# Optimization experiments

Hardware: AMD Instinct MI355X
Metric: run time of the kernel (lower is better)

## Reference

```python
"""Hybrid decoder layer with parallel head groups (Hymba-style integration).

One layer: RMSNorm -> a single combined input projection whose columns are split between
(A) a gated DeltaNet head group (short causal conv on q/k/v, per-head decay, chunked delta rule)
and (B) a forgetting-attention (FoX) head group (softmax attention plus a cumulative log-forget-gate
bias, swept in 128-query blocks). Both groups read the same normalised input. Their outputs are
concatenated over heads into a single output projection and added to the residual. This is followed
by RMSNorm -> SwiGLU FFN -> residual add, then a sigmoid-gated per-layer input embedding added to the
residual, and a final RMSNorm.

Inputs:  x (BATCH, SEQ, D_MODEL) float32, p (DEPTH, BATCH, SEQ, 256) float32, plus weights.
Output:  (BATCH, SEQ, D_MODEL)
"""
import jax, jax.numpy as jnp
from jax import lax
import numpy as np

D_MODEL = 1024
BATCH = 8
SEQ = 2048
DEPTH = 1

PLE_DIM = 256
MIX_WIDTH = D_MODEL
GDN_WIDTH = D_MODEL // 2
GDN_HEAD_DIM = 128
GDN_HEADS = GDN_WIDTH // GDN_HEAD_DIM
FOX_WIDTH = MIX_WIDTH - GDN_WIDTH
FOX_HEAD_DIM = 64
FOX_HEADS = FOX_WIDTH // FOX_HEAD_DIM
CONV_WIDTH = 4
CHUNK = 64
Q_BLOCK = 128
D_FF = -(-8 * D_MODEL // (3 * 256)) * 256
EPS = 1e-6

IN_SIZES = [3 * GDN_WIDTH, GDN_WIDTH, GDN_HEADS, GDN_HEADS, 3 * FOX_WIDTH, FOX_HEADS]
D_IN = sum(IN_SIZES)
IN_SPLITS = [sum(IN_SIZES[:i + 1]) for i in range(len(IN_SIZES) - 1)]


def rmsnorm(x, w):
    xf = x.astype(jnp.float32)
    y = xf * lax.rsqrt(jnp.mean(xf * xf, axis=-1, keepdims=True) + EPS)
    return (y * w.astype(jnp.float32)).astype(x.dtype)


def l2norm(x):
    return x * lax.rsqrt(jnp.sum(x * x, axis=-1, keepdims=True) + EPS)


def causal_depthwise_conv(x, w):
    c = x.shape[-1]
    return lax.conv_general_dilated(
        x, w.astype(x.dtype)[:, None, :], window_strides=(1,),
        padding=[(CONV_WIDTH - 1, 0)], dimension_numbers=('NWC', 'WIO', 'NWC'),
        feature_group_count=c)


def gated_delta_rule(q, k, v, g, beta):
    '''Chunked gated delta rule. q,k (B,S,H,dk), v (B,S,H,dv), g log-decay (B,S,H), beta (B,S,H).
    S_t = exp(g_t) (I - beta_t k_t k_t^T) S_{t-1} + beta_t k_t v_t^T ;  o_t = S_t^T q_t.'''
    b, s, h, dk = q.shape
    dv = v.shape[-1]
    n = s // CHUNK

    def chunk(t):
        return jnp.moveaxis(t.reshape((b, n, CHUNK, h) + t.shape[3:]), 3, 2)

    q = chunk(q * (dk ** -0.5))
    k, v, g, beta = chunk(k), chunk(v), chunk(g), chunk(beta)
    gc = jnp.cumsum(g, axis=-1)
    lower = jnp.tril(jnp.ones((CHUNK, CHUNK), bool))
    strict = jnp.tril(jnp.ones((CHUNK, CHUNK), bool), -1)
    diff = gc[..., :, None] - gc[..., None, :]
    decay = jnp.where(lower, jnp.exp(jnp.where(lower, diff, 0.0)), 0.0)
    kb = k * beta[..., None]
    vb = v * beta[..., None]
    kk = jnp.einsum('bnhid,bnhjd->bnhij', kb, k) * decay
    a_mat = jnp.where(strict, kk, 0.0) + jnp.eye(CHUNK, dtype=kk.dtype)
    rhs = jnp.concatenate([vb, kb * jnp.exp(gc)[..., None]], axis=-1)
    sol = lax.linalg.triangular_solve(a_mat, rhs, left_side=True, lower=True, unit_diagonal=True)
    u, w = sol[..., :dv], sol[..., dv:]
    qk = jnp.where(lower, jnp.einsum('bnhid,bnhjd->bnhij', q, k) * decay, 0.0)

    def step(state, xs):
        q_c, k_c, u_c, w_c, gc_c, qk_c = xs
        v_new = u_c - jnp.einsum('bhcd,bhde->bhce', w_c, state)
        o = (jnp.einsum('bhcd,bhde->bhce', q_c * jnp.exp(gc_c)[..., None], state)
             + jnp.einsum('bhij,bhje->bhie', qk_c, v_new))
        g_last = gc_c[..., -1]
        k_dec = k_c * jnp.exp(g_last[..., None] - gc_c)[..., None]
        state = state * jnp.exp(g_last)[..., None, None] + jnp.einsum('bhcd,bhce->bhde', k_dec, v_new)
        return state, o

    xs = tuple(jnp.moveaxis(t, 1, 0) for t in (q, k, u, w, gc, qk))
    state0 = jnp.zeros((b, h, dk, dv), jnp.float32)
    _, o = lax.scan(step, state0, xs)
    o = jnp.moveaxis(jnp.moveaxis(o, 0, 1), 2, 3)
    return o.reshape(b, s, h, dv)


def forgetting_attention(q, k, v, log_f):
    '''FoX: softmax(q.k/sqrt(d) + c_t - c_s) over s<=t, c = cumsum(log f). q,k,v (B,S,H,d), log_f (B,S,H).'''
    b, s, h, d = q.shape
    scale = d ** -0.5
    c = jnp.cumsum(log_f.astype(jnp.float32), axis=1).transpose(0, 2, 1)
    q, k, v = (t.transpose(0, 2, 1, 3) for t in (q, k, v))
    outs = []
    for blk in range(s // Q_BLOCK):
        q0, q1 = blk * Q_BLOCK, (blk + 1) * Q_BLOCK
        logits = jnp.einsum('bhqd,bhkd->bhqk', q[:, :, q0:q1], k[:, :, :q1],
                            preferred_element_type=jnp.float32) * scale
        logits = logits + c[:, :, q0:q1, None] - c[:, :, None, :q1]
        causal = jnp.arange(q0, q1)[:, None] >= jnp.arange(q1)[None, :]
        logits = jnp.where(causal, logits, -jnp.inf)
        prob = jax.nn.softmax(logits, axis=-1)
        outs.append(jnp.einsum('bhqk,bhkd->bhqd', prob.astype(v.dtype), v[:, :, :q1]))
    o = jnp.concatenate(outs, axis=2)
    return o.transpose(0, 2, 1, 3)


def setup_inputs(seed: int = 0) -> dict:
    key = jax.random.key(seed)
    ks = jax.random.split(key, 20)
    f32 = jnp.float32
    nrm = lambda k, shape, s: jax.random.normal(k, shape, f32) * s
    gain = lambda k, shape: 1.0 + 0.1 * jax.random.normal(k, shape, f32)
    dt = jnp.exp(jax.random.uniform(ks[5], (DEPTH, GDN_HEADS), f32) * (np.log(0.1) - np.log(0.001)) + np.log(0.001))
    dt_bias = dt + jnp.log(-jnp.expm1(-dt))
    return {
        'x': nrm(ks[0], (BATCH, SEQ, D_MODEL), 1.0),
        'p': nrm(ks[1], (DEPTH, BATCH, SEQ, PLE_DIM), 1.0),
        'attn_norm_w': gain(ks[2], (DEPTH, D_MODEL)),
        'w_in': nrm(ks[3], (DEPTH, D_MODEL, D_IN), D_MODEL ** -0.5),
        'conv_w': nrm(ks[4], (DEPTH, CONV_WIDTH, 3 * GDN_WIDTH), CONV_WIDTH ** -0.5),
        'a_log': jnp.log(jax.random.uniform(ks[6], (DEPTH, GDN_HEADS), f32, 1.0, 16.0)),
        'dt_bias': dt_bias,
        'gdn_norm_w': gain(ks[7], (DEPTH, GDN_HEAD_DIM)),
        'fox_f_bias': 3.0 + 0.5 * jax.random.normal(ks[8], (DEPTH, FOX_HEADS), f32),
        'w_out': nrm(ks[9], (DEPTH, MIX_WIDTH, D_MODEL), MIX_WIDTH ** -0.5),
        'ffn_norm_w': gain(ks[10], (DEPTH, D_MODEL)),
        'w_gate_up': nrm(ks[11], (DEPTH, D_MODEL, 2 * D_FF), D_MODEL ** -0.5),
        'w_down': nrm(ks[12], (DEPTH, D_FF, D_MODEL), D_FF ** -0.5),
        'ple_norm_w': gain(ks[13], (DEPTH, D_MODEL)),
        'w_ple_gate': nrm(ks[14], (DEPTH, D_MODEL, D_MODEL), D_MODEL ** -0.5),
        'w_ple_proj': nrm(ks[15], (DEPTH, PLE_DIM, D_MODEL), PLE_DIM ** -0.5),
        'final_norm_w': gain(ks[16], (D_MODEL,)),
    }


def reference(x, p, attn_norm_w, w_in, conv_w, a_log, dt_bias, gdn_norm_w, fox_f_bias, w_out,
              ffn_norm_w, w_gate_up, w_down, ple_norm_w, w_ple_gate, w_ple_proj, final_norm_w):
    b, s, _ = x.shape
    f32 = jnp.float32
    h = x
    for i in range(DEPTH):
        xn = rmsnorm(h, attn_norm_w[i])
        proj = xn @ w_in[i]
        g_qkv, g_z, g_a, g_b, f_qkv, f_f = jnp.split(proj, IN_SPLITS, axis=-1)

        g_qkv = jax.nn.silu(causal_depthwise_conv(g_qkv, conv_w[i])).astype(f32)
        gq, gk, gv = jnp.split(g_qkv.reshape(b, s, 3 * GDN_HEADS, GDN_HEAD_DIM), 3, axis=2)
        gq, gk = l2norm(gq), l2norm(gk)
        beta = jax.nn.sigmoid(g_b.astype(f32))
        g_decay = -jnp.exp(a_log[i].astype(f32)) * jax.nn.softplus(g_a.astype(f32) + dt_bias[i].astype(f32))
        o_g = gated_delta_rule(gq, gk, gv, g_decay, beta)
        o_g = o_g * lax.rsqrt(jnp.mean(o_g * o_g, axis=-1, keepdims=True) + EPS) * gdn_norm_w[i].astype(f32)
        o_g = o_g * jax.nn.silu(g_z.astype(f32)).reshape(b, s, GDN_HEADS, GDN_HEAD_DIM)
        o_g = o_g.reshape(b, s, GDN_WIDTH).astype(h.dtype)

        fq, fk, fv = jnp.split(f_qkv.reshape(b, s, 3 * FOX_HEADS, FOX_HEAD_DIM), 3, axis=2)
        log_f = jax.nn.log_sigmoid(f_f.astype(f32) + fox_f_bias[i].astype(f32))
        o_f = forgetting_attention(fq, fk, fv, log_f).reshape(b, s, FOX_WIDTH).astype(h.dtype)

        h = h + jnp.concatenate([o_g, o_f], axis=-1) @ w_out[i]

        hn = rmsnorm(h, ffn_norm_w[i])
        gate, up = jnp.split(hn @ w_gate_up[i], 2, axis=-1)
        h = h + (jax.nn.silu(gate) * up) @ w_down[i]

        ple_gate = jax.nn.sigmoid(rmsnorm(h, ple_norm_w[i]) @ w_ple_gate[i])
        h = h + ple_gate * (p[i] @ w_ple_proj[i])
    return rmsnorm(h, final_norm_w)
```

## Files before the change

### kernel.hip

```cpp
#include <hip/hip_runtime.h>
#include <hip/hip_cooperative_groups.h>
#include <cstdio>
#include <cstdint>
namespace cg = cooperative_groups;

typedef unsigned short u16;
typedef __attribute__((ext_vector_type(8))) short bf16x8;
typedef __attribute__((ext_vector_type(4))) float f32x4;

#define NTOK 16384
#define SEQ 2048
#define DM 1024
#define DFF 2816
#define PROJW 3072
#define NIN_PAD 3712
#define EPSV 1e-6f
#define NPHASE 12
#define SMEM_MAIN 71680

struct P {
  const float *x, *p, *attn_norm_w, *w_in, *conv_w, *a_log, *dt_bias, *gdn_norm_w, *fox_f_bias, *w_out,
      *ffn_norm_w, *w_gate_up, *w_down, *ple_norm_w, *w_ple_gate, *w_ple_proj, *final_norm_w;
  float* h;
  u16 *wt_in, *wt_out, *wt_gu, *wt_down, *wt_pg, *wt_pp;
  u16 *actA;
  u16 *pb;
  u16 *proj;
  u16 *vt;
  float *gates;
  float *cf;
  u16 *gM, *gC;
  u16 *gQ, *gO;
  u16 *gS;
  float *gdl;
  unsigned *counters;
  unsigned *bar;
};

typedef __attribute__((ext_vector_type(2))) float f32x2_t;
typedef __attribute__((ext_vector_type(2))) __bf16 bf16x2_t;
__device__ __forceinline__ u16 f2bf(float f) { return __builtin_bit_cast(u16, (__bf16)f); }
__device__ __forceinline__ float bf2f(u16 h) { return __uint_as_float(((unsigned)h) << 16); }
__device__ __forceinline__ unsigned pack2(float a, float b) {
  f32x2_t f = {a, b};
  return __builtin_bit_cast(unsigned, __builtin_convertvector(f, bf16x2_t));
}
__device__ __forceinline__ float siluf(float v) { return v / (1.f + __expf(-v)); }
__device__ __forceinline__ float sigmoidf_(float v) { return 1.f / (1.f + __expf(-v)); }
__device__ __forceinline__ f32x4 mfma16(bf16x8 a, bf16x8 b, f32x4 c) {
  return __builtin_amdgcn_mfma_f32_16x16x32_bf16(a, b, c, 0, 0, 0);
}
#define LDS_FENCE() asm volatile("s_waitcnt lgkmcnt(0)" ::: "memory")

__device__ __forceinline__ int colmap(int kind, int nn) {
  if (kind == 0) {
    if (nn < 2048) return nn;
    if (nn < 3584) return nn + 8;
    if (nn < 3588) return 2048 + (nn - 3584);
    if (nn < 3592) return 2052 + (nn - 3588);
    if (nn < 3600) return nn;
    return -1;
  } else if (kind == 2) {
    int i = nn >> 7, wc = (nn >> 6) & 1, u = (nn >> 5) & 1, j = nn & 31;
    return u * DFF + 64 * i + 32 * wc + j;
  }
  return nn;
}

__device__ void transpose_item(const float* __restrict__ src, int ldsrc, u16* __restrict__ dst, int K,
                               int kt, int nt, int kind, float* tile) {
  int tid = threadIdx.x;
  asm volatile("" : "+v"(tid));
  const int c = tid & 63, r0 = tid >> 6;
  const int ncol = colmap(kind, nt * 64 + c);
#pragma unroll 4
  for (int i = 0; i < 16; i++) {
    int r = r0 + 4 * i;
    float v = (ncol >= 0) ? src[(size_t)(kt * 64 + r) * ldsrc + ncol] : 0.f;
    tile[r * 65 + c] = v;
  }
  __syncthreads();
#pragma unroll 4
  for (int i = 0; i < 16; i++) {
    int rn = r0 + 4 * i;
    dst[(size_t)(nt * 64 + rn) * K + kt * 64 + c] = f2bf(tile[c * 65 + rn]);
  }
  __syncthreads();
}

__device__ __forceinline__ void rmsnorm_row(const float* src, const float* __restrict__ w,
                                            u16* dstb, float* dstf, int row) {
  const int lane = threadIdx.x & 63;
  float4 v[4];
  float ss = 0.f;
#pragma unroll
  for (int i = 0; i < 4; i++) {
    v[i] = *(const float4*)&src[(size_t)row * DM + i * 256 + lane * 4];
    ss += v[i].x * v[i].x + v[i].y * v[i].y + v[i].z * v[i].z + v[i].w * v[i].w;
  }
#pragma unroll
  for (int off = 32; off >= 1; off >>= 1) ss += __shfl_xor(ss, off);
  const float r = rsqrtf(ss * (1.f / DM) + EPSV);
#pragma unroll
  for (int i = 0; i < 4; i++) {
    const int col = i * 256 + lane * 4;
    float4 wv = *(const float4*)&w[col];
    float y0 = v[i].x * r * wv.x, y1 = v[i].y * r * wv.y, y2 = v[i].z * r * wv.z, y3 = v[i].w * r * wv.w;
    if (dstb) {
      uint2 o; o.x = pack2(y0, y1); o.y = pack2(y2, y3);
      *(uint2*)&dstb[(size_t)row * DM + col] = o;
    } else {
      *(float4*)&dstf[(size_t)row * DM + col] = make_float4(y0, y1, y2, y3);
    }
  }
}

__device__ void phase_prep(const P& p, unsigned char* smem) {
  float* tile = (float*)smem;
  if (blockIdx.x == 0 && threadIdx.x < 16) p.counters[threadIdx.x] = 0u;
  for (int it = blockIdx.x; it < 16 * 58; it += gridDim.x) transpose_item(p.w_in, 3600, p.wt_in, 1024, it % 16, it / 16, 0, tile);
  const int wave = threadIdx.x >> 6, lane = threadIdx.x & 63;
  for (int rb = blockIdx.x; rb < NTOK / 4; rb += gridDim.x) {
    const int row = rb * 4 + wave;
    rmsnorm_row(p.x, p.attn_norm_w, p.actA, nullptr, row);
    float4 pv = *(const float4*)&p.p[(size_t)row * 256 + lane * 4];
    uint2 o; o.x = pack2(pv.x, pv.y); o.y = pack2(pv.z, pv.w);
    *(uint2*)&p.pb[(size_t)row * 256 + lane * 4] = o;
  }
}

__device__ void phase_rmsnorm(const float* src, const float* w, u16* dstb, float* dstf) {
  const int wave = threadIdx.x >> 6;
  for (int rb = blockIdx.x; rb < NTOK / 4; rb += gridDim.x) rmsnorm_row(src, w, dstb, dstf, rb * 4 + wave);
}

#define GK 64
struct GemmSmem { u16 a[2][128 * GK]; u16 b[2][128 * GK]; };

__device__ __forceinline__ void gemm_tile(const u16* __restrict__ A, int lda, const u16* __restrict__ Bt, int ldb,
                                          int K, int m0, int n0, GemmSmem& s, f32x4 (&acc)[4][4]) {
  const int tid = threadIdx.x, lane = tid & 63, wave = tid >> 6;
  const int wr = wave >> 1, wc = wave & 1;
  const int l15 = lane & 15, g = lane >> 4;
  const int nk = K / GK;
  const int drow = 8 * wave + (lane >> 3);
  const int dchunk = (lane & 7) ^ ((4 * (wave & 1) + (lane >> 4)) & 7);
  const u16* Ap = A + (size_t)(m0 + drow) * lda + dchunk * 8;
  const u16* Bp = Bt + (size_t)(n0 + drow) * ldb + dchunk * 8;
  const size_t sa = (size_t)32 * lda, sb = (size_t)32 * ldb;
#define G_DMA(bufi, koff) do { \
    _Pragma("unroll") for (int _i = 0; _i < 4; _i++) { \
      __builtin_amdgcn_global_load_lds((const unsigned*)(Ap + _i * sa + (koff)), (unsigned*)&s.a[bufi][(32 * _i + 8 * wave) * GK], 16, 0, 0); \
      __builtin_amdgcn_global_load_lds((const unsigned*)(Bp + _i * sb + (koff)), (unsigned*)&s.b[bufi][(32 * _i + 8 * wave) * GK], 16, 0, 0); \
    } } while (0)
  const int fo0 = l15 * GK + ((g ^ (l15 >> 1)) * 8);
  const int fo1 = l15 * GK + (((4 + g) ^ (l15 >> 1)) * 8);
  G_DMA(0, 0);
  asm volatile("s_waitcnt vmcnt(0)" ::: "memory");
  __builtin_amdgcn_s_barrier();
  asm volatile("" ::: "memory");
  for (int kt = 0; kt < nk; kt++) {
    const int buf = kt & 1;
    if (kt + 1 < nk) { if (buf) G_DMA(0, (kt + 1) * GK); else G_DMA(1, (kt + 1) * GK); }
    const u16* sa_ = &s.a[buf][(wr * 64) * GK];
    const u16* sb_ = &s.b[buf][(wc * 64) * GK];
#pragma unroll
    for (int ks = 0; ks < 2; ks++) {
      const int fo = ks ? fo1 : fo0;
      bf16x8 af[4], bfr[4];
#pragma unroll
      for (int mi = 0; mi < 4; mi++) af[mi] = *(const bf16x8*)&sa_[mi * 16 * GK + fo];
#pragma unroll
      for (int ni = 0; ni < 4; ni++) bfr[ni] = *(const bf16x8*)&sb_[ni * 16 * GK + fo];
#pragma unroll
      for (int mi = 0; mi < 4; mi++)
#pragma unroll
        for (int ni = 0; ni < 4; ni++) acc[mi][ni] = mfma16(af[mi], bfr[ni], acc[mi][ni]);
    }
    asm volatile("s_waitcnt vmcnt(0) lgkmcnt(0)" ::: "memory");
    __builtin_amdgcn_s_barrier();
    asm volatile("" ::: "memory");
  }
}

#define ZERO_ACC(acc) _Pragma("unroll") for (int _i = 0; _i < 4; _i++) _Pragma("unroll") for (int _j = 0; _j < 4; _j++) acc[_i][_j] = (f32x4){0.f, 0.f, 0.f, 0.f};

__device__ void phase_inproj(const P& p, unsigned char* smem) {
  GemmSmem& s = *(GemmSmem*)smem;
  const int lane = threadIdx.x & 63, wave = threadIdx.x >> 6, wr = wave >> 1, wc = wave & 1, l15 = lane & 15, g = lane >> 4;
  const int ntiles = 128 * 29;
  for (int tl = blockIdx.x; tl < ntiles; tl += gridDim.x) {
    const int mt = tl & 127, nt = tl >> 7;
    const int m0 = mt * 128, n0 = nt * 128;
    f32x4 acc[4][4];
    ZERO_ACC(acc);
    gemm_tile(p.actA, DM, p.wt_in, DM, DM, m0, n0, s, acc);
#pragma unroll
    for (int mi = 0; mi < 4; mi++)
#pragma unroll
      for (int ni = 0; ni < 4; ni++) {
        const int rowb = m0 + wr * 64 + mi * 16 + g * 4;
        const int col = n0 + wc * 64 + ni * 16 + l15;
        if (nt < 24) {
#pragma unroll
          for (int r = 0; r < 4; r++) p.proj[(size_t)(rowb + r) * PROJW + col] = f2bf(acc[mi][ni][r]);
        } else if (nt < 28) {
          const int cc = col - 3072, hh = cc >> 6, d = cc & 63;
          const int b = rowb >> 11, sq = rowb & 2047;
          uint2 o; o.x = pack2(acc[mi][ni][0], acc[mi][ni][1]); o.y = pack2(acc[mi][ni][2], acc[mi][ni][3]);
          *(uint2*)&p.vt[((size_t)((b * 8 + hh) * 64 + d)) * SEQ + sq] = o;
        } else {
          if (col < 3600) {
#pragma unroll
            for (int r = 0; r < 4; r++) p.gates[(size_t)(rowb + r) * 16 + (col - 3584)] = acc[mi][ni][r];
          }
        }
      }
  }
}

__device__ void phase_outproj(const P& p, unsigned char* smem) {
  GemmSmem& s = *(GemmSmem*)smem;
  const int lane = threadIdx.x & 63, wave = threadIdx.x >> 6, wr = wave >> 1, wc = wave & 1, l15 = lane & 15, g = lane >> 4;
  for (int tl = blockIdx.x; tl < 128 * 8; tl += gridDim.x) {
    const int mt = tl & 127, nt = tl >> 7;
    const int m0 = mt * 128, n0 = nt * 128;
    f32x4 acc[4][4];
    ZERO_ACC(acc);
    gemm_tile(p.actA, DM, p.wt_out, DM, DM, m0, n0, s, acc);
#pragma unroll
    for (int mi = 0; mi < 4; mi++)
#pragma unroll
      for (int ni = 0; ni < 4; ni++) {
        const int rowb = m0 + wr * 64 + mi * 16 + g * 4;
        const int col = n0 + wc * 64 + ni * 16 + l15;
#pragma unroll
        for (int r = 0; r < 4; r++) {
          size_t idx = (size_t)(rowb + r) * DM + col;
          p.h[idx] = p.x[idx] + acc[mi][ni][r];
        }
      }
  }
}

__device__ void phase_gateup(const P& p, unsigned char* smem) {
  GemmSmem& s = *(GemmSmem*)smem;
  u16* act = p.proj;
  const int lane = threadIdx.x & 63, wave = threadIdx.x >> 6, wr = wave >> 1, wc = wave & 1, l15 = lane & 15, g = lane >> 4;
  for (int tl = blockIdx.x; tl < 128 * 44; tl += gridDim.x) {
    const int mt = tl & 127, nt = tl >> 7;
    const int m0 = mt * 128, n0 = nt * 128;
    f32x4 acc[4][4];
    ZERO_ACC(acc);
    gemm_tile(p.actA, DM, p.wt_gu, DM, DM, m0, n0, s, acc);
#pragma unroll
    for (int mi = 0; mi < 4; mi++)
#pragma unroll
      for (int ni = 0; ni < 2; ni++) {
        const int rowb = m0 + wr * 64 + mi * 16 + g * 4;
        const int col = 64 * nt + 32 * wc + 16 * ni + l15;
#pragma unroll
        for (int r = 0; r < 4; r++) {
          float gt = acc[mi][ni][r], up = acc[mi][ni + 2][r];
          act[(size_t)(rowb + r) * DFF + col] = f2bf(siluf(gt) * up);
        }
      }
  }
}

__device__ void phase_down(const P& p, unsigned char* smem) {
  GemmSmem& s = *(GemmSmem*)smem;
  const u16* act = p.proj;
  const int lane = threadIdx.x & 63, wave = threadIdx.x >> 6, wr = wave >> 1, wc = wave & 1, l15 = lane & 15, g = lane >> 4;
  for (int tl = blockIdx.x; tl < 128 * 8; tl += gridDim.x) {
    const int mt = tl & 127, nt = tl >> 7;
    const int m0 = mt * 128, n0 = nt * 128;
    f32x4 acc[4][4];
    ZERO_ACC(acc);
    gemm_tile(act, DFF, p.wt_down, DFF, DFF, m0, n0, s, acc);
#pragma unroll
    for (int mi = 0; mi < 4; mi++)
#pragma unroll
      for (int ni = 0; ni < 4; ni++) {
        const int rowb = m0 + wr * 64 + mi * 16 + g * 4;
        const int col = n0 + wc * 64 + ni * 16 + l15;
#pragma unroll
        for (int r = 0; r < 4; r++) {
          size_t idx = (size_t)(rowb + r) * DM + col;
          p.h[idx] += acc[mi][ni][r];
        }
      }
  }
}

__device__ void phase_ple(const P& p, unsigned char* smem) {
  GemmSmem& s = *(GemmSmem*)smem;
  const int lane = threadIdx.x & 63, wave = threadIdx.x >> 6, wr = wave >> 1, wc = wave & 1, l15 = lane & 15, g = lane >> 4;
  for (int tl = blockIdx.x; tl < 128 * 8; tl += gridDim.x) {
    const int mt = tl & 127, nt = tl >> 7;
    const int m0 = mt * 128, n0 = nt * 128;
    f32x4 acc[4][4], acc2[4][4];
    ZERO_ACC(acc);
    gemm_tile(p.actA, DM, p.wt_pg, DM, DM, m0, n0, s, acc);
#pragma unroll
    for (int mi = 0; mi < 4; mi++)
#pragma unroll
      for (int ni = 0; ni < 4; ni++)
#pragma unroll
        for (int r = 0; r < 4; r++) acc[mi][ni][r] = sigmoidf_(acc[mi][ni][r]);
    ZERO_ACC(acc2);
    gemm_tile(p.pb, 256, p.wt_pp, 256, 256, m0, n0, s, acc2);
#pragma unroll
    for (int mi = 0; mi < 4; mi++)
#pragma unroll
      for (int ni = 0; ni < 4; ni++) {
        const int rowb = m0 + wr * 64 + mi * 16 + g * 4;
        const int col = n0 + wc * 64 + ni * 16 + l15;
#pragma unroll
        for (int r = 0; r < 4; r++) {
          size_t idx = (size_t)(rowb + r) * DM + col;
          p.h[idx] += acc[mi][ni][r] * acc2[mi][ni][r];
        }
      }
  }
}

#define QLD 136
#define KLD 72
struct GdnSmem {
  u16 qb[64 * QLD];
  u16 kn[64 * QLD];
  u16 vb[64 * QLD];
  float Am[64 * 64];
  float gc[64], beta[64], be[64];
};
static_assert(offsetof(GdnSmem, kn) == 17408 && offsetof(GdnSmem, vb) == 34816 && offsetof(GdnSmem, Am) == 52224, "layout");

__device__ __forceinline__ void unpack8(const uint4& v, float (&f)[8]) {
  f[0] = bf2f((u16)(v.x & 0xffffu)); f[1] = bf2f((u16)(v.x >> 16));
  f[2] = bf2f((u16)(v.y & 0xffffu)); f[3] = bf2f((u16)(v.y >> 16));
  f[4] = bf2f((u16)(v.z & 0xffffu)); f[5] = bf2f((u16)(v.z >> 16));
  f[6] = bf2f((u16)(v.w & 0xffffu)); f[7] = bf2f((u16)(v.w >> 16));
}
__device__ __forceinline__ void unpack4(const uint2& v, float (&f)[4]) {
  f[0] = bf2f((u16)(v.x & 0xffffu)); f[1] = bf2f((u16)(v.x >> 16));
  f[2] = bf2f((u16)(v.y & 0xffffu)); f[3] = bf2f((u16)(v.y >> 16));
}

__device__ void gdn_unit(const P& p, int unit, GdnSmem& s) {
  int tid = threadIdx.x;
  asm volatile("" : "+v"(tid));
  int lane = tid & 63, wave = tid >> 6;
  int l15 = lane & 15, g = lane >> 4;
#define GDN_REFRESH() do { tid = threadIdx.x; asm volatile("" : "+v"(tid) :: "memory"); lane = tid & 63; wave = tid >> 6; l15 = lane & 15; g = lane >> 4; } while (0)
  const int bh = unit >> 5, n = unit & 31;
  const int b = bh >> 2, h = bh & 3;
  const int tb = b * SEQ;
  const int s0 = n * 64;
  u16* const qk_s = s.qb;
  u16* const WU = s.kn;
  u16* const kdT = (u16*)((unsigned char*)s.kn + 32768);
  __syncthreads();
  if (wave == 0) {
    const int t = tb + s0 + lane;
    const float ga = p.gates[(size_t)t * 16 + h], gb = p.gates[(size_t)t * 16 + 4 + h];
    const float xx = ga + p.dt_bias[h];
    const float sp = (xx > 20.f) ? xx : log1pf(__expf(xx));
    float gg = -__expf(p.a_log[h]) * sp;
#pragma unroll
    for (int off = 1; off < 64; off <<= 1) {
      float nb = __shfl_up(gg, off);
      if (lane >= off) gg += nb;
    }
    const float bt = sigmoidf_(gb);
    s.gc[lane] = gg;
    s.beta[lane] = bt;
    s.be[lane] = bt * __expf(gg);
  }
  {
    const int ch = tid & 15, rg = tid >> 4;
#pragma unroll 1
    for (int mat = 0; mat < 3; mat++) {
      const int col0 = mat * 512 + h * 128 + ch * 8;
      float cw[4][8];
#pragma unroll
      for (int k = 0; k < 4; k++) {
        const float4 w0 = *(const float4*)&p.conv_w[k * 1536 + col0];
        const float4 w1 = *(const float4*)&p.conv_w[k * 1536 + col0 + 4];
        cw[k][0] = w0.x; cw[k][1] = w0.y; cw[k][2] = w0.z; cw[k][3] = w0.w;
        cw[k][4] = w1.x; cw[k][5] = w1.y; cw[k][6] = w1.z; cw[k][7] = w1.w;
      }
      uint4 xr[7];
#pragma unroll
      for (int j = 0; j < 7; j++) {
        const int sp = s0 + 4 * rg + j - 3;
        xr[j] = (sp >= 0) ? *(const uint4*)&p.proj[(size_t)(tb + sp) * PROJW + col0] : make_uint4(0u, 0u, 0u, 0u);
      }
      float xf[7][8];
#pragma unroll
      for (int j = 0; j < 7; j++) unpack8(xr[j], xf[j]);
      u16* dst = (mat == 0) ? s.qb : ((mat == 1) ? s.kn : s.vb);
#pragma unroll
      for (int r = 0; r < 4; r++) {
        float val[8];
        float ss = 0.f;
#pragma unroll
// ... 491 lines not shown
      bf16x8 pf[2][2];
#pragma unroll
      for (int mi = 0; mi < 2; mi++) {
        const int qpos = q0 + 16 * mi + l15;
        float mx = -1e30f;
#pragma unroll
        for (int t = 0; t < 4; t++) {
          const float ckv[4] = {ck[t].x, ck[t].y, ck[t].z, ck[t].w};
#pragma unroll
          for (int r = 0; r < 4; r++) {
            float lg = ST[mi][t][r] * (0.125f * LOG2E) + (cq[mi] - ckv[r]);
            if (diag && (k0 + 16 * t + 4 * g + r > qpos)) lg = -1e30f;
            ST[mi][t][r] = lg;
            mx = fmaxf(mx, lg);
          }
        }
        mx = fmaxf(mx, __shfl_xor(mx, 16));
        mx = fmaxf(mx, __shfl_xor(mx, 32));
        const float mn = fmaxf(m[mi], mx);
        const float alpha = __builtin_amdgcn_exp2f(m[mi] - mn);
        m[mi] = mn;
        float ps = 0.f;
#pragma unroll
        for (int t = 0; t < 4; t++)
#pragma unroll
          for (int r = 0; r < 4; r++) {
            const float pe = __builtin_amdgcn_exp2f(ST[mi][t][r] - mn);
            ST[mi][t][r] = pe;
            ps += pe;
          }
        lsum[mi] = lsum[mi] * alpha + ps;
#pragma unroll
        for (int kk = 0; kk < 2; kk++) {
          uint4 pk;
          pk.x = pack2(ST[mi][2 * kk][0], ST[mi][2 * kk][1]); pk.y = pack2(ST[mi][2 * kk][2], ST[mi][2 * kk][3]);
          pk.z = pack2(ST[mi][2 * kk + 1][0], ST[mi][2 * kk + 1][1]); pk.w = pack2(ST[mi][2 * kk + 1][2], ST[mi][2 * kk + 1][3]);
          pf[mi][kk] = __builtin_bit_cast(bf16x8, pk);
        }
#pragma unroll
        for (int r = 0; r < 4; r++) {
          const float ar = __shfl(alpha, 4 * g + r);
#pragma unroll
          for (int nd = 0; nd < 4; nd++) O[mi][nd][r] *= ar;
        }
      }
#pragma unroll
      for (int nd = 0; nd < 4; nd++)
#pragma unroll
        for (int kk = 0; kk < 2; kk++) {
          const uint2 vlo = *(const uint2*)&Vs[(16 * nd + l15) * ALD + 32 * kk + 4 * g];
          const uint2 vhi = *(const uint2*)&Vs[(16 * nd + l15) * ALD + 32 * kk + 16 + 4 * g];
          const bf16x8 vf = __builtin_bit_cast(bf16x8, make_uint4(vlo.x, vlo.y, vhi.x, vhi.y));
          O[0][nd] = mfma16(pf[0][kk], vf, O[0][nd]);
          O[1][nd] = mfma16(pf[1][kk], vf, O[1][nd]);
        }
    }
    if (kt + 1 < ntile_blk) {
      const int nb = buf ^ 1;
      *(uint4*)&s.k[nb][srow * ALD + scol] = rk0; *(uint4*)&s.k[nb][(srow + 32) * ALD + scol] = rk1;
      *(uint4*)&s.v[nb][srow * ALD + scol] = rv0; *(uint4*)&s.v[nb][(srow + 32) * ALD + scol] = rv1;
      if (tid < 64) s.ck[nb][tid] = rck;
    }
    __syncthreads();
  }
#pragma unroll
  for (int mi = 0; mi < 2; mi++) {
    float l = lsum[mi];
    l += __shfl_xor(l, 16);
    l += __shfl_xor(l, 32);
    const float inv = 1.f / l;
#pragma unroll
    for (int r = 0; r < 4; r++) {
      const float ir = __shfl(inv, 4 * g + r);
      const int t = b * SEQ + q0 + 16 * mi + 4 * g + r;
#pragma unroll
      for (int nd = 0; nd < 4; nd++) p.actA[(size_t)t * DM + 512 + hf * 64 + 16 * nd + l15] = f2bf(O[mi][nd][r] * ir);
    }
  }
}

__device__ void deferred_transpose(const P& p, int it, float* tile) {
  const int n1 = 16 * 16, n2 = n1 + 16 * 88, n3 = n2 + 44 * 16, n4 = n3 + 16 * 16;
  if (it < n1) { transpose_item(p.w_out, 1024, p.wt_out, 1024, it % 16, it / 16, 1, tile); }
  else if (it < n2) { int j = it - n1; transpose_item(p.w_gate_up, 2 * DFF, p.wt_gu, 1024, j % 16, j / 16, 2, tile); }
  else if (it < n3) { int j = it - n2; transpose_item(p.w_down, 1024, p.wt_down, DFF, j % 44, j / 44, 1, tile); }
  else if (it < n4) { int j = it - n3; transpose_item(p.w_ple_gate, 1024, p.wt_pg, 1024, j % 16, j / 16, 1, tile); }
  else { int j = it - n4; transpose_item(p.w_ple_proj, 1024, p.wt_pp, 256, j % 4, j / 4, 1, tile); }
}
#define N_DEFER (16 * 16 + 16 * 88 + 44 * 16 + 16 * 16 + 4 * 16)

__device__ void phase_mixer(const P& p, unsigned char* smem, int rr) {
  volatile int* s_item_p = (volatile int*)(smem + SMEM_MAIN + 16);
  for (;;) {
    __syncthreads();
    if (threadIdx.x == 0) *s_item_p = (int)atomicAdd(&p.counters[rr], 1u);
    __syncthreads();
    const int item = *s_item_p;
    if (item >= NSCAN + 1024 + N_DEFER) break;
    if (item < NSCAN) { scan_unit(p, item, *(ScanSmem*)smem); }
    else if (item < NSCAN + 1024) { attn_unit(p, item - NSCAN, *(AttnSmem*)smem); }
    else { deferred_transpose(p, item - NSCAN - 1024, (float*)smem); }
  }
}

#define XB_TMO      128
#define XB_XCNT(j)  (256  + 64 * (j))
#define XB_XSUB(j)  (1280 + 64 * (j))
#define XB_XGEN(j)  (2304 + 64 * (j))
#define XB_TOP      3328
#define XB_TOPGEN   3392
#define XCD_BAR_WORDS 3456
#define XB_SPIN_CAP (1u << 20)
#define LAS __attribute__((address_space(3)))
__device__ __forceinline__ unsigned xb_ld(unsigned* p) { return __hip_atomic_load(p, __ATOMIC_RELAXED, __HIP_MEMORY_SCOPE_AGENT); }
__device__ __forceinline__ unsigned xb_add(unsigned* p, unsigned v) { return __hip_atomic_fetch_add(p, v, __ATOMIC_RELAXED, __HIP_MEMORY_SCOPE_AGENT); }
__device__ __forceinline__ unsigned xb_xcc_id() { return (unsigned)__builtin_amdgcn_s_getreg((3 << 11) | 20) & 0xFu; }
#define XB_SPIN(cond, bar) do { unsigned _sp = 0; while (cond) { __builtin_amdgcn_s_sleep(1); \
    if ((++_sp & 255u) == 0u) { if (xb_ld(&(bar)[XB_TMO])) break; if (_sp > XB_SPIN_CAP) { atomicAdd(&(bar)[XB_TMO], 1u); break; } } } } while (0)
struct XcdBarrier { unsigned* bar; unsigned x; volatile LAS unsigned* st; };
__device__ __forceinline__ XcdBarrier xcd_barrier_post(unsigned* bar, volatile LAS unsigned* st) {
  XcdBarrier b; b.bar = bar; b.x = xb_xcc_id(); b.st = st;
  if (threadIdx.x == 0) (void)xb_add(&bar[XB_XCNT(b.x)], 1u);
  return b;
}
__device__ __forceinline__ void xcd_barrier_complete(unsigned* bar, unsigned x, unsigned& nloc, unsigned& nx) {
  const unsigned G = gridDim.x * gridDim.y * gridDim.z;
  unsigned sum, cnt, mine, sp = 0u;
  for (;;) {
    sum = 0u; cnt = 0u; mine = 0u;
#pragma unroll
    for (unsigned j = 0; j < 16; ++j) { const unsigned c = xb_ld(&bar[XB_XCNT(j)]); sum += c; cnt += (c > 0u) ? 1u : 0u; mine = (j == x) ? c : mine; }
    if (sum == G) break;
    __builtin_amdgcn_s_sleep(1);
    if ((++sp & 255u) == 0u) { if (xb_ld(&bar[XB_TMO])) break; if (sp > XB_SPIN_CAP) { atomicAdd(&bar[XB_TMO], 1u); break; } }
  }
  nloc = mine > 0u ? mine : 1u; nx = cnt > 0u ? cnt : 1u;
}
__device__ __forceinline__ void xcd_barrier(const XcdBarrier& b) {
  asm volatile("s_waitcnt vmcnt(0)" ::: "memory");
  __syncthreads();
  if (threadIdx.x == 0) {
    unsigned* bar = b.bar;
    __builtin_amdgcn_s_waitcnt(0);
    unsigned nloc = b.st[0], nx = b.st[1];
    if (nloc == 0u) { xcd_barrier_complete(bar, b.x, nloc, nx); b.st[0] = nloc; b.st[1] = nx; }
    const unsigned old = xb_add(&bar[XB_XSUB(b.x)], 1u);
    const unsigned gen = old / nloc;
    if (old + 1u == (gen + 1u) * nloc) {
      __builtin_amdgcn_fence(__ATOMIC_RELEASE, "agent");
      asm volatile("s_waitcnt vmcnt(0)" ::: "memory");
      const unsigned og = xb_add(&bar[XB_TOP], 1u);
      const unsigned tg = og / nx;
      if (og + 1u == (tg + 1u) * nx) xb_add(&bar[XB_TOPGEN], 1u);
      else XB_SPIN(xb_ld(&bar[XB_TOPGEN]) == tg, bar);
      __builtin_amdgcn_fence(__ATOMIC_ACQUIRE, "agent");
      xb_add(&bar[XB_XGEN(b.x)], 1u);
      asm volatile("s_waitcnt vmcnt(0)" ::: "memory");
    } else {
      XB_SPIN(xb_ld(&bar[XB_XGEN(b.x)]) == gen, bar);
      __builtin_amdgcn_fence(__ATOMIC_ACQUIRE, "agent");
      asm volatile("s_waitcnt vmcnt(0)" ::: "memory");
    }
  }
  __syncthreads();
}

__global__ void __launch_bounds__(256, 2) mega(P p, int lo, int hi) {
  __shared__ __attribute__((aligned(16))) unsigned char smem[SMEM_MAIN + 32];
  cg::grid_group grid = cg::this_grid();
  uint4* xbw = (uint4*)(smem + SMEM_MAIN);
  if (threadIdx.x == 0) *xbw = make_uint4(0u, 0u, 0u, 0u);
  __syncthreads();
  XcdBarrier xb = xcd_barrier_post(p.bar, (volatile LAS unsigned*)xbw);
  if (hi < 0) grid.sync();
#define REP0 1
#define REP2 1
#define REP3 1
#define REP4 1
#define SEAM(k) if (lo <= k && k + 1 < hi) xcd_barrier(xb);
#if !defined(ONLY) || ONLY == 0
  if (lo <= 0 && 0 < hi) { for (int rr = 0; rr < REP0; rr++) { phase_prep(p, smem); if (rr + 1 < REP0) xcd_barrier(xb); } }
#endif
  SEAM(0)
#if !defined(ONLY) || ONLY == 1
  if (lo <= 1 && 1 < hi) phase_inproj(p, smem);
#endif
  SEAM(1)
#if !defined(ONLY) || ONLY == 2
  if (lo <= 2 && 2 < hi) { for (int rr = 0; rr < REP2; rr++) { phase_gdnprep(p, smem); if (rr + 1 < REP2) xcd_barrier(xb); } }
#endif
  SEAM(2)
#if !defined(ONLY) || ONLY == 3
  if (lo <= 3 && 3 < hi) { for (int rr = 0; rr < REP3; rr++) { phase_mixer(p, smem, rr); if (rr + 1 < REP3) xcd_barrier(xb); } }
#endif
  SEAM(3)
#if !defined(ONLY) || ONLY == 4
  if (lo <= 4 && 4 < hi) { for (int rr = 0; rr < REP4; rr++) { phase_gout(p, smem); if (rr + 1 < REP4) xcd_barrier(xb); } }
#endif
  SEAM(4)
#if !defined(ONLY) || ONLY == 5
  if (lo <= 5 && 5 < hi) phase_outproj(p, smem);
#endif
  SEAM(5)
  if (lo <= 6 && 6 < hi) phase_rmsnorm(p.h, p.ffn_norm_w, p.actA, nullptr);
  SEAM(6)
#if !defined(ONLY) || ONLY == 7
  if (lo <= 7 && 7 < hi) phase_gateup(p, smem);
#endif
  SEAM(7)
#if !defined(ONLY) || ONLY == 8
  if (lo <= 8 && 8 < hi) phase_down(p, smem);
#endif
  SEAM(8)
  if (lo <= 9 && 9 < hi) phase_rmsnorm(p.h, p.ple_norm_w, p.actA, nullptr);
  SEAM(9)
#if !defined(ONLY) || ONLY == 10
  if (lo <= 10 && 10 < hi) phase_ple(p, smem);
#endif
  SEAM(10)
  if (lo <= 11 && 11 < hi) phase_rmsnorm(p.h, p.final_norm_w, nullptr, p.h);
}

static_assert(sizeof(GemmSmem) <= SMEM_MAIN && sizeof(GdnSmem) <= SMEM_MAIN && sizeof(ScanSmem) <= SMEM_MAIN &&
              sizeof(GoutSmem) <= SMEM_MAIN && sizeof(AttnSmem) <= SMEM_MAIN && 64 * 65 * 4 <= SMEM_MAIN, "smem");

extern "C" void kernel_launch(void* const* d_in, const int* in_sizes, int n_in, void* d_out, int out_size,
                              void* d_ws, size_t ws_size, hipStream_t stream) {
  static int grid_blocks = 0;
  if (!grid_blocks) {
    int dev = 0, cus = 0, per_cu = 0;
    hipGetDevice(&dev);
    hipDeviceGetAttribute(&cus, hipDeviceAttributeMultiprocessorCount, dev);
    hipOccupancyMaxActiveBlocksPerMultiprocessor(&per_cu, mega, 256, 0);
    if (per_cu > 2) per_cu = 2;
    if (per_cu < 1) per_cu = 1;
    grid_blocks = cus * per_cu;
  }
  P p{};
  const float* const* in = (const float* const*)d_in;
  p.x = in[0]; p.p = in[1]; p.attn_norm_w = in[2]; p.w_in = in[3]; p.conv_w = in[4]; p.a_log = in[5];
  p.dt_bias = in[6]; p.gdn_norm_w = in[7]; p.fox_f_bias = in[8]; p.w_out = in[9]; p.ffn_norm_w = in[10];
  p.w_gate_up = in[11]; p.w_down = in[12]; p.ple_norm_w = in[13]; p.w_ple_gate = in[14]; p.w_ple_proj = in[15];
  p.final_norm_w = in[16];
  p.h = (float*)d_out;
  unsigned char* ws = (unsigned char*)d_ws;
  size_t off = 0;
  auto take = [&](size_t bytes) { unsigned char* r = ws + off; off += (bytes + 255) & ~(size_t)255; return r; };
  p.counters = (unsigned*)take(256);
  p.bar = (unsigned*)take(XCD_BAR_WORDS * 4);
  p.wt_in = (u16*)take((size_t)NIN_PAD * 1024 * 2);
  p.wt_out = (u16*)take((size_t)1024 * 1024 * 2);
  p.wt_gu = (u16*)take((size_t)2 * DFF * 1024 * 2);
  p.wt_down = (u16*)take((size_t)1024 * DFF * 2);
  p.wt_pg = (u16*)take((size_t)1024 * 1024 * 2);
  p.wt_pp = (u16*)take((size_t)1024 * 256 * 2);
  p.actA = (u16*)take((size_t)NTOK * 1024 * 2);
  p.pb = (u16*)take((size_t)NTOK * 256 * 2);
  p.proj = (u16*)take((size_t)NTOK * PROJW * 2);
  p.vt = (u16*)take((size_t)64 * 64 * SEQ * 2);
  p.gates = (float*)take((size_t)NTOK * 16 * 4);
  p.cf = (float*)take((size_t)64 * SEQ * 4);
  p.gM = (u16*)take((size_t)1024 * 16384 * 2);
  p.gC = (u16*)take((size_t)1024 * 16384 * 2);
  p.gdl = (float*)take(1024 * 4);
  if (off > ws_size) fprintf(stderr, "workspace too small: need %zu have %zu\n", off, ws_size);
  u16* ob = (u16*)d_out;
  p.gS = ob;
  p.gQ = ob + (size_t)1024 * 16384;
  p.gO = ob + (size_t)1024 * 16384 + (size_t)1024 * 8192;
  hipMemsetAsync(p.bar, 0, XCD_BAR_WORDS * 4, stream);
  int lo = 0, hi = NPHASE;
  void* args[] = {&p, &lo, &hi};
  hipError_t e = hipLaunchCooperativeKernel((void*)mega, dim3(grid_blocks), dim3(256), args, 0, stream);
  if (e != hipSuccess) fprintf(stderr, "cooperative launch failed: %s (grid %d)\n", hipGetErrorString(e), grid_blocks);
}
```

Baseline: 1.156 ms.

## Fuse RMSNorms into GEMM epilogues via atomic row sum-of-squares and folded norm weights

Removes the three standalone RMSNorm phases and their grid barriers. Each residual-producing GEMM epilogue now writes h plus a bf16 copy and atomically accumulates per-row sums of squares. The next GEMM applies the rsqrt scale in its epilogue, with the norm weights folded into the transposed weights. The MFMA operands are also swapped so epilogue stores are vectorised row-contiguous. This adds atomics, reuses the gM buffer for hb, and changes rounding because it normalises after the bf16 matmul rather than before.

```diff
diff --git a/kernel.hip b/kernel.hip
--- a/kernel.hip
+++ b/kernel.hip
@@ -15,7 +15,7 @@
 #define PROJW 3072
 #define NIN_PAD 3712
 #define EPSV 1e-6f
-#define NPHASE 12
+#define NPHASE 10
 #define SMEM_MAIN 71680
 
 struct P {
@@ -35,6 +35,8 @@
   float *gdl;
   unsigned *counters;
   unsigned *bar;
+  u16 *hb;
+  float *rss;
 };
 
 typedef __attribute__((ext_vector_type(2))) float f32x2_t;
@@ -68,7 +70,7 @@
 }
 
 __device__ void transpose_item(const float* __restrict__ src, int ldsrc, u16* __restrict__ dst, int K,
-                               int kt, int nt, int kind, float* tile) {
+                               int kt, int nt, int kind, float* tile, const float* __restrict__ kscale = nullptr) {
   int tid = threadIdx.x;
   asm volatile("" : "+v"(tid));
   const int c = tid & 63, r0 = tid >> 6;
@@ -77,6 +79,7 @@
   for (int i = 0; i < 16; i++) {
     int r = r0 + 4 * i;
     float v = (ncol >= 0) ? src[(size_t)(kt * 64 + r) * ldsrc + ncol] : 0.f;
+    if (kscale) v *= kscale[kt * 64 + r];
     tile[r * 65 + c] = v;
   }
   __syncthreads();
@@ -118,6 +121,7 @@
 __device__ void phase_prep(const P& p, unsigned char* smem) {
   float* tile = (float*)smem;
   if (blockIdx.x == 0 && threadIdx.x < 16) p.counters[threadIdx.x] = 0u;
+  for (int i = blockIdx.x * 256 + threadIdx.x; i < 3 * NTOK; i += gridDim.x * 256) p.rss[i] = 0.f;
   for (int it = blockIdx.x; it < 16 * 58; it += gridDim.x) transpose_item(p.w_in, 3600, p.wt_in, 1024, it % 16, it / 16, 0, tile);
   const int wave = threadIdx.x >> 6, lane = threadIdx.x & 63;
   for (int rb = blockIdx.x; rb < NTOK / 4; rb += gridDim.x) {
@@ -134,12 +138,31 @@
   for (int rb = blockIdx.x; rb < NTOK / 4; rb += gridDim.x) rmsnorm_row(src, w, dstb, dstf, rb * 4 + wave);
 }
 
+__device__ void phase_final(const P& p) {
+  const int wave = threadIdx.x >> 6, lane = threadIdx.x & 63;
+  for (int rb = blockIdx.x; rb < NTOK / 4; rb += gridDim.x) {
+    const int row = rb * 4 + wave;
+    const float r = rsqrtf(p.rss[2 * NTOK + row] * (1.f / DM) + EPSV);
+#pragma unroll
+    for (int i = 0; i < 4; i++) {
+      const int col = i * 256 + lane * 4;
+      float4 v = *(const float4*)&p.h[(size_t)row * DM + col];
+      const float4 wv = *(const float4*)&p.final_norm_w[col];
+      v.x *= r * wv.x; v.y *= r * wv.y; v.z *= r * wv.z; v.w *= r * wv.w;
+      *(float4*)&p.h[(size_t)row * DM + col] = v;
+    }
+  }
+}
+
 #define GK 64
 struct GemmSmem { u16 a[2][128 * GK]; u16 b[2][128 * GK]; };
 
+template <bool SWAP>
 __device__ __forceinline__ void gemm_tile(const u16* __restrict__ A, int lda, const u16* __restrict__ Bt, int ldb,
                                           int K, int m0, int n0, GemmSmem& s, f32x4 (&acc)[4][4]) {
-  const int tid = threadIdx.x, lane = tid & 63, wave = tid >> 6;
+  int tid = threadIdx.x;
+  asm volatile("" : "+v"(tid));
+  const int lane = tid & 63, wave = tid >> 6;
   const int wr = wave >> 1, wc = wave & 1;
   const int l15 = lane & 15, g = lane >> 4;
   const int nk = K / GK;
@@ -175,7 +198,7 @@
 #pragma unroll
       for (int mi = 0; mi < 4; mi++)
 #pragma unroll
-        for (int ni = 0; ni < 4; ni++) acc[mi][ni] = mfma16(af[mi], bfr[ni], acc[mi][ni]);
+        for (int ni = 0; ni < 4; ni++) acc[mi][ni] = SWAP ? mfma16(bfr[ni], af[mi], acc[mi][ni]) : mfma16(af[mi], bfr[ni], acc[mi][ni]);
     }
     asm volatile("s_waitcnt vmcnt(0) lgkmcnt(0)" ::: "memory");
     __builtin_amdgcn_s_barrier();
@@ -184,6 +207,18 @@
 }
 
 #define ZERO_ACC(acc) _Pragma("unroll") for (int _i = 0; _i < 4; _i++) _Pragma("unroll") for (int _j = 0; _j < 4; _j++) acc[_i][_j] = (f32x4){0.f, 0.f, 0.f, 0.f};
+
+__device__ __forceinline__ void row_sumsq_add(f32x4 (&sq)[4][4], float* rss, int row0, int l15, int g) {
+#pragma unroll
+  for (int mi = 0; mi < 4; mi++) {
+    float v = 0.f;
+#pragma unroll
+    for (int ni = 0; ni < 4; ni++) v += (sq[mi][ni][0] + sq[mi][ni][1]) + (sq[mi][ni][2] + sq[mi][ni][3]);
+    v += __shfl_xor(v, 16);
+    v += __shfl_xor(v, 32);
+    if (g == 0) atomicAdd(&rss[row0 + mi * 16 + l15], v);
+  }
+}
 
 __device__ void phase_inproj(const P& p, unsigned char* smem) {
   GemmSmem& s = *(GemmSmem*)smem;
@@ -194,28 +229,35 @@
     const int m0 = mt * 128, n0 = nt * 128;
     f32x4 acc[4][4];
     ZERO_ACC(acc);
-    gemm_tile(p.actA, DM, p.wt_in, DM, DM, m0, n0, s, acc);
-#pragma unroll
-    for (int mi = 0; mi < 4; mi++)
-#pragma unroll
-      for (int ni = 0; ni < 4; ni++) {
-        const int rowb = m0 + wr * 64 + mi * 16 + g * 4;
-        const int col = n0 + wc * 64 + ni * 16 + l15;
-        if (nt < 24) {
-#pragma unroll
-          for (int r = 0; r < 4; r++) p.proj[(size_t)(rowb + r) * PROJW + col] = f2bf(acc[mi][ni][r]);
-        } else if (nt < 28) {
+    if (nt >= 24 && nt < 28) {
+      gemm_tile<false>(p.actA, DM, p.wt_in, DM, DM, m0, n0, s, acc);
+#pragma unroll
+      for (int mi = 0; mi < 4; mi++)
+#pragma unroll
+        for (int ni = 0; ni < 4; ni++) {
+          const int rowb = m0 + wr * 64 + mi * 16 + g * 4;
+          const int col = n0 + wc * 64 + ni * 16 + l15;
           const int cc = col - 3072, hh = cc >> 6, d = cc & 63;
           const int b = rowb >> 11, sq = rowb & 2047;
           uint2 o; o.x = pack2(acc[mi][ni][0], acc[mi][ni][1]); o.y = pack2(acc[mi][ni][2], acc[mi][ni][3]);
           *(uint2*)&p.vt[((size_t)((b * 8 + hh) * 64 + d)) * SEQ + sq] = o;
-        } else {
-          if (col < 3600) {
-#pragma unroll
-            for (int r = 0; r < 4; r++) p.gates[(size_t)(rowb + r) * 16 + (col - 3584)] = acc[mi][ni][r];
+        }
+    } else {
+      gemm_tile<true>(p.actA, DM, p.wt_in, DM, DM, m0, n0, s, acc);
+#pragma unroll
+      for (int mi = 0; mi < 4; mi++)
+#pragma unroll
+        for (int ni = 0; ni < 4; ni++) {
+          const int row = m0 + wr * 64 + mi * 16 + l15;
+          const int col = n0 + wc * 64 + ni * 16 + g * 4;
+          if (nt < 24) {
+            uint2 o; o.x = pack2(acc[mi][ni][0], acc[mi][ni][1]); o.y = pack2(acc[mi][ni][2], acc[mi][ni][3]);
+            *(uint2*)&p.proj[(size_t)row * PROJW + col] = o;
+          } else if (col < 3600) {
+            *(float4*)&p.gates[(size_t)row * 16 + (col - 3584)] = make_float4(acc[mi][ni][0], acc[mi][ni][1], acc[mi][ni][2], acc[mi][ni][3]);
           }
         }
-      }
+    }
   }
 }
 
@@ -227,19 +269,20 @@
     const int m0 = mt * 128, n0 = nt * 128;
     f32x4 acc[4][4];
     ZERO_ACC(acc);
-    gemm_tile(p.actA, DM, p.wt_out, DM, DM, m0, n0, s, acc);
+    gemm_tile<true>(p.actA, DM, p.wt_out, DM, DM, m0, n0, s, acc);
 #pragma unroll
     for (int mi = 0; mi < 4; mi++)
 #pragma unroll
       for (int ni = 0; ni < 4; ni++) {
-        const int rowb = m0 + wr * 64 + mi * 16 + g * 4;
-        const int col = n0 + wc * 64 + ni * 16 + l15;
-#pragma unroll
-        for (int r = 0; r < 4; r++) {
-          size_t idx = (size_t)(rowb + r) * DM + col;
-          p.h[idx] = p.x[idx] + acc[mi][ni][r];
-        }
-      }
+        const size_t idx = (size_t)(m0 + wr * 64 + mi * 16 + l15) * DM + n0 + wc * 64 + ni * 16 + g * 4;
+        const float4 xv = *(const float4*)&p.x[idx];
+        const float h0 = xv.x + acc[mi][ni][0], h1 = xv.y + acc[mi][ni][1], h2 = xv.z + acc[mi][ni][2], h3 = xv.w + acc[mi][ni][3];
+        *(float4*)&p.h[idx] = make_float4(h0, h1, h2, h3);
+        uint2 o; o.x = pack2(h0, h1); o.y = pack2(h2, h3);
+        *(uint2*)&p.hb[idx] = o;
+        acc[mi][ni] = (f32x4){h0 * h0, h1 * h1, h2 * h2, h3 * h3};
+      }
+    row_sumsq_add(acc, p.rss, m0 + wr * 64, l15, g);
   }
 }
 
@@ -252,19 +295,21 @@
     const int m0 = mt * 128, n0 = nt * 128;
     f32x4 acc[4][4];
     ZERO_ACC(acc);
-    gemm_tile(p.actA, DM, p.wt_gu, DM, DM, m0, n0, s, acc);
-#pragma unroll
-    for (int mi = 0; mi < 4; mi++)
+    gemm_tile<true>(p.hb, DM, p.wt_gu, DM, DM, m0, n0, s, acc);
+#pragma unroll
+    for (int mi = 0; mi < 4; mi++) {
+      const int row = m0 + wr * 64 + mi * 16 + l15;
+      const float rs = rsqrtf(p.rss[row] * (1.f / DM) + EPSV);
 #pragma unroll
       for (int ni = 0; ni < 2; ni++) {
-        const int rowb = m0 + wr * 64 + mi * 16 + g * 4;
-        const int col = 64 * nt + 32 * wc + 16 * ni + l15;
-#pragma unroll
-        for (int r = 0; r < 4; r++) {
-          float gt = acc[mi][ni][r], up = acc[mi][ni + 2][r];
-          act[(size_t)(rowb + r) * DFF + col] = f2bf(siluf(gt) * up);
-        }
-      }
+        const int col = 64 * nt + 32 * wc + 16 * ni + g * 4;
+        float v[4];
+#pragma unroll
+        for (int r = 0; r < 4; r++) v[r] = siluf(acc[mi][ni][r] * rs) * (acc[mi][ni + 2][r] * rs);
+        uint2 o; o.x = pack2(v[0], v[1]); o.y = pack2(v[2], v[3]);
+        *(uint2*)&act[(size_t)row * DFF + col] = o;
+      }
+    }
   }
 }
 
@@ -277,19 +322,20 @@
     const int m0 = mt * 128, n0 = nt * 128;
     f32x4 acc[4][4];
     ZERO_ACC(acc);
-    gemm_tile(act, DFF, p.wt_down, DFF, DFF, m0, n0, s, acc);
+    gemm_tile<true>(act, DFF, p.wt_down, DFF, DFF, m0, n0, s, acc);
 #pragma unroll
     for (int mi = 0; mi < 4; mi++)
 #pragma unroll
       for (int ni = 0; ni < 4; ni++) {
-        const int rowb = m0 + wr * 64 + mi * 16 + g * 4;
-        const int col = n0 + wc * 64 + ni * 16 + l15;
-#pragma unroll
-        for (int r = 0; r < 4; r++) {
-          size_t idx = (size_t)(rowb + r) * DM + col;
-          p.h[idx] += acc[mi][ni][r];
-        }
-      }
+        const size_t idx = (size_t)(m0 + wr * 64 + mi * 16 + l15) * DM + n0 + wc * 64 + ni * 16 + g * 4;
+        const float4 hv = *(const float4*)&p.h[idx];
+        const float h0 = hv.x + acc[mi][ni][0], h1 = hv.y + acc[mi][ni][1], h2 = hv.z + acc[mi][ni][2], h3 = hv.w + acc[mi][ni][3];
+        *(float4*)&p.h[idx] = make_float4(h0, h1, h2, h3);
+        uint2 o; o.x = pack2(h0, h1); o.y = pack2(h2, h3);
+        *(uint2*)&p.actA[idx] = o;
+        acc[mi][ni] = (f32x4){h0 * h0, h1 * h1, h2 * h2, h3 * h3};
+      }
+    row_sumsq_add(acc, p.rss + NTOK, m0 + wr * 64, l15, g);
   }
 }
 
@@ -301,27 +347,29 @@
     const int m0 = mt * 128, n0 = nt * 128;
     f32x4 acc[4][4], acc2[4][4];
     ZERO_ACC(acc);
-    gemm_tile(p.actA, DM, p.wt_pg, DM, DM, m0, n0, s, acc);
+    gemm_tile<true>(p.actA, DM, p.wt_pg, DM, DM, m0, n0, s, acc);
+#pragma unroll
+    for (int mi = 0; mi < 4; mi++) {
+      const float rs = rsqrtf(p.rss[NTOK + m0 + wr * 64 + mi * 16 + l15] * (1.f / DM) + EPSV);
+#pragma unroll
+      for (int ni = 0; ni < 4; ni++)
+#pragma unroll
+        for (int r = 0; r < 4; r++) acc[mi][ni][r] = sigmoidf_(acc[mi][ni][r] * rs);
+    }
+    ZERO_ACC(acc2);
+    gemm_tile<true>(p.pb, 256, p.wt_pp, 256, 256, m0, n0, s, acc2);
 #pragma unroll
     for (int mi = 0; mi < 4; mi++)
 #pragma unroll
-      for (int ni = 0; ni < 4; ni++)
-#pragma unroll
-        for (int r = 0; r < 4; r++) acc[mi][ni][r] = sigmoidf_(acc[mi][ni][r]);
-    ZERO_ACC(acc2);
-    gemm_tile(p.pb, 256, p.wt_pp, 256, 256, m0, n0, s, acc2);
-#pragma unroll
-    for (int mi = 0; mi < 4; mi++)
-#pragma unroll
       for (int ni = 0; ni < 4; ni++) {
-        const int rowb = m0 + wr * 64 + mi * 16 + g * 4;
-        const int col = n0 + wc * 64 + ni * 16 + l15;
-#pragma unroll
-        for (int r = 0; r < 4; r++) {
-          size_t idx = (size_t)(rowb + r) * DM + col;
-          p.h[idx] += acc[mi][ni][r] * acc2[mi][ni][r];
-        }
-      }
+        const size_t idx = (size_t)(m0 + wr * 64 + mi * 16 + l15) * DM + n0 + wc * 64 + ni * 16 + g * 4;
+        const float4 hv = *(const float4*)&p.h[idx];
+        const float h0 = hv.x + acc[mi][ni][0] * acc2[mi][ni][0], h1 = hv.y + acc[mi][ni][1] * acc2[mi][ni][1];
+        const float h2 = hv.z + acc[mi][ni][2] * acc2[mi][ni][2], h3 = hv.w + acc[mi][ni][3] * acc2[mi][ni][3];
+        *(float4*)&p.h[idx] = make_float4(h0, h1, h2, h3);
+        acc2[mi][ni] = (f32x4){h0 * h0, h1 * h1, h2 * h2, h3 * h3};
+      }
+    row_sumsq_add(acc2, p.rss + 2 * NTOK, m0 + wr * 64, l15, g);
   }
 }
 
@@ -979,9 +1027,9 @@
 __device__ void deferred_transpose(const P& p, int it, float* tile) {
   const int n1 = 16 * 16, n2 = n1 + 16 * 88, n3 = n2 + 44 * 16, n4 = n3 + 16 * 16;
   if (it < n1) { transpose_item(p.w_out, 1024, p.wt_out, 1024, it % 16, it / 16, 1, tile); }
-  else if (it < n2) { int j = it - n1; transpose_item(p.w_gate_up, 2 * DFF, p.wt_gu, 1024, j % 16, j / 16, 2, tile); }
+  else if (it < n2) { int j = it - n1; transpose_item(p.w_gate_up, 2 * DFF, p.wt_gu, 1024, j % 16, j / 16, 2, tile, p.ffn_norm_w); }
   else if (it < n3) { int j = it - n2; transpose_item(p.w_down, 1024, p.wt_down, DFF, j % 44, j / 44, 1, tile); }
-  else if (it < n4) { int j = it - n3; transpose_item(p.w_ple_gate, 1024, p.wt_pg, 1024, j % 16, j / 16, 1, tile); }
+  else if (it < n4) { int j = it - n3; transpose_item(p.w_ple_gate, 1024, p.wt_pg, 1024, j % 16, j / 16, 1, tile, p.ple_norm_w); }
   else { int j = it - n4; transpose_item(p.w_ple_proj, 1024, p.wt_pp, 256, j % 4, j / 4, 1, tile); }
 }
 #define N_DEFER (16 * 16 + 16 * 88 + 44 * 16 + 16 * 16 + 4 * 16)
@@ -1070,13 +1118,9 @@
   __syncthreads();
   XcdBarrier xb = xcd_barrier_post(p.bar, (volatile LAS unsigned*)xbw);
   if (hi < 0) grid.sync();
-#define REP0 1
-#define REP2 1
-#define REP3 1
-#define REP4 1
 #define SEAM(k) if (lo <= k && k + 1 < hi) xcd_barrier(xb);
 #if !defined(ONLY) || ONLY == 0
-  if (lo <= 0 && 0 < hi) { for (int rr = 0; rr < REP0; rr++) { phase_prep(p, smem); if (rr + 1 < REP0) xcd_barrier(xb); } }
+  if (lo <= 0 && 0 < hi) phase_prep(p, smem);
 #endif
   SEAM(0)
 #if !defined(ONLY) || ONLY == 1
@@ -1084,38 +1128,34 @@
 #endif
   SEAM(1)
 #if !defined(ONLY) || ONLY == 2
-  if (lo <= 2 && 2 < hi) { for (int rr = 0; rr < REP2; rr++) { phase_gdnprep(p, smem); if (rr + 1 < REP2) xcd_barrier(xb); } }
+  if (lo <= 2 && 2 < hi) phase_gdnprep(p, smem);
 #endif
   SEAM(2)
 #if !defined(ONLY) || ONLY == 3
-  if (lo <= 3 && 3 < hi) { for (int rr = 0; rr < REP3; rr++) { phase_mixer(p, smem, rr); if (rr + 1 < REP3) xcd_barrier(xb); } }
+  if (lo <= 3 && 3 < hi) phase_mixer(p, smem, 0);
 #endif
   SEAM(3)
 #if !defined(ONLY) || ONLY == 4
-  if (lo <= 4 && 4 < hi) { for (int rr = 0; rr < REP4; rr++) { phase_gout(p, smem); if (rr + 1 < REP4) xcd_barrier(xb); } }
+  if (lo <= 4 && 4 < hi) phase_gout(p, smem);
 #endif
   SEAM(4)
 #if !defined(ONLY) || ONLY == 5
   if (lo <= 5 && 5 < hi) phase_outproj(p, smem);
 #endif
   SEAM(5)
-  if (lo <= 6 && 6 < hi) phase_rmsnorm(p.h, p.ffn_norm_w, p.actA, nullptr);
+#if !defined(ONLY) || ONLY == 6
+  if (lo <= 6 && 6 < hi) phase_gateup(p, smem);
+#endif
   SEAM(6)
 #if !defined(ONLY) || ONLY == 7
-  if (lo <= 7 && 7 < hi) phase_gateup(p, smem);
+  if (lo <= 7 && 7 < hi) phase_down(p, smem);
 #endif
   SEAM(7)
 #if !defined(ONLY) || ONLY == 8
-  if (lo <= 8 && 8 < hi) phase_down(p, smem);
+  if (lo <= 8 && 8 < hi) phase_ple(p, smem);
 #endif
   SEAM(8)
-  if (lo <= 9 && 9 < hi) phase_rmsnorm(p.h, p.ple_norm_w, p.actA, nullptr);
-  SEAM(9)
-#if !defined(ONLY) || ONLY == 10
-  if (lo <= 10 && 10 < hi) phase_ple(p, smem);
-#endif
-  SEAM(10)
-  if (lo <= 11 && 11 < hi) phase_rmsnorm(p.h, p.final_norm_w, nullptr, p.h);
+  if (lo <= 9 && 9 < hi) phase_final(p);
 }
 
 static_assert(sizeof(GemmSmem) <= SMEM_MAIN && sizeof(GdnSmem) <= SMEM_MAIN && sizeof(ScanSmem) <= SMEM_MAIN &&
@@ -1160,6 +1200,8 @@
   p.gM = (u16*)take((size_t)1024 * 16384 * 2);
   p.gC = (u16*)take((size_t)1024 * 16384 * 2);
   p.gdl = (float*)take(1024 * 4);
+  p.rss = (float*)take((size_t)3 * NTOK * 4);
+  p.hb = p.gM;
   if (off > ws_size) fprintf(stderr, "workspace too small: need %zu have %zu\n", off, ws_size);
   u16* ob = (u16*)d_out;
   p.gS = ob;
```

New measurement: 1.128 ms. -2.4%, faster.
